# Kernel optimization log

Measured on AMD Instinct MI355X. Metric: run time of the kernel, lower is better.

The kernel has to match this reference:

```python
import jax, jax.numpy as jnp
from jax import lax

D_MODEL = 1024
BATCH = 1
SEQ = 16384
DEPTH = 4

CHUNK = 64
MEM_LEN = 256
D_MIX = D_MODEL
HEAD_DIM = 64
SSM_WIDTH = D_MIX // 2
SSM_HEADS = SSM_WIDTH // HEAD_DIM
SSM_GROUPS = 2
SSM_STATE = 128
CONV_WIDTH = 4
CONV_DIM = SSM_WIDTH + 2 * SSM_GROUPS * SSM_STATE
SSM_IN = CONV_DIM + SSM_WIDTH + SSM_HEADS
RWKV_WIDTH = D_MIX // 4
RWKV_HEADS = RWKV_WIDTH // HEAD_DIM
DECAY_LORA = 64
AAA_LORA = 64
RWKV_IN = 4 * RWKV_WIDTH + DECAY_LORA + AAA_LORA
XATTN_WIDTH = D_MIX - SSM_WIDTH - RWKV_WIDTH
XATTN_HEADS = XATTN_WIDTH // HEAD_DIM
XATTN_IN = 2 * XATTN_WIDTH
IN_WIDTH = SSM_IN + RWKV_IN + XATTN_IN
NORM_EPS = 1e-6
LNX_EPS = 64e-5
L2_EPS = 1e-12


def rmsnorm(x, w):
    xf = x.astype(jnp.float32)
    y = xf * lax.rsqrt(jnp.mean(xf * xf, axis=-1, keepdims=True) + NORM_EPS)
    return (y * w.astype(jnp.float32)).astype(x.dtype)


def causal_dwconv(u, w, b):
    L = u.shape[1]
    up = jnp.pad(u, ((0, 0), (CONV_WIDTH - 1, 0), (0, 0)))
    out = b
    for j in range(CONV_WIDTH):
        out = out + up[:, j:j + L, :] * w[j]
    return out


def ssd_chunked(xs, dt, A, Bg, Cg):
    b, l, h, p = xs.shape
    g, n = Bg.shape[2], Bg.shape[3]
    nc = l // CHUNK
    rep = h // g
    Bh = jnp.repeat(Bg, rep, axis=2).reshape(b, nc, CHUNK, h, n)
    Ch = jnp.repeat(Cg, rep, axis=2).reshape(b, nc, CHUNK, h, n)
    xdt = (xs * dt[..., None]).reshape(b, nc, CHUNK, h, p)
    a_cs = jnp.cumsum((dt * A).reshape(b, nc, CHUNK, h), axis=2)
    seg = a_cs[:, :, :, None, :] - a_cs[:, :, None, :, :]
    causal = jnp.tril(jnp.ones((CHUNK, CHUNK), dtype=bool))[None, None, :, :, None]
    decay_qs = jnp.exp(jnp.where(causal, seg, -jnp.inf))
    scores = jnp.einsum('bcqhn,bcshn->bcqsh', Ch, Bh) * decay_qs
    y_diag = jnp.einsum('bcqsh,bcshp->bcqhp', scores, xdt)
    decay_to_end = jnp.exp(a_cs[:, :, -1:, :] - a_cs)
    states = jnp.einsum('bcqhn,bcqhp->bchpn', Bh * decay_to_end[..., None], xdt)
    chunk_decay = jnp.exp(a_cs[:, :, -1, :])

    def step(carry, inp):
        st, dec = inp
        return carry * dec[:, :, None, None] + st, carry

    init = jnp.zeros((b, h, p, n), jnp.float32)
    _, prev = lax.scan(step, init, (jnp.moveaxis(states, 1, 0), jnp.moveaxis(chunk_decay, 1, 0)))
    prev = jnp.moveaxis(prev, 0, 1)
    y_off = jnp.einsum('bcqhn,bchpn->bcqhp', Ch * jnp.exp(a_cs)[..., None], prev)
    return (y_diag + y_off).reshape(b, l, h, p)


def mamba2_group(u, conv_w, conv_b, dt_bias, a_log, d_skip, norm_w):
    b, l, _ = u.shape
    xbc = jax.nn.silu(causal_dwconv(u[..., :CONV_DIM], conv_w, conv_b)).astype(jnp.float32)
    z = u[..., CONV_DIM:CONV_DIM + SSM_WIDTH].astype(jnp.float32)
    dt_raw = u[..., CONV_DIM + SSM_WIDTH:].astype(jnp.float32)
    xs = xbc[..., :SSM_WIDTH].reshape(b, l, SSM_HEADS, HEAD_DIM)
    Bg = xbc[..., SSM_WIDTH:SSM_WIDTH + SSM_GROUPS * SSM_STATE].reshape(b, l, SSM_GROUPS, SSM_STATE)
    Cg = xbc[..., SSM_WIDTH + SSM_GROUPS * SSM_STATE:].reshape(b, l, SSM_GROUPS, SSM_STATE)
    dt = jax.nn.softplus(dt_raw + dt_bias.astype(jnp.float32))
    A = -jnp.exp(a_log.astype(jnp.float32))
    y = ssd_chunked(xs, dt, A, Bg, Cg) + d_skip.astype(jnp.float32)[:, None] * xs
    y = y.reshape(b, l, SSM_WIDTH) * jax.nn.silu(z)
    yg = y.reshape(b, l, SSM_GROUPS, SSM_WIDTH // SSM_GROUPS)
    yg = yg * lax.rsqrt(jnp.mean(yg * yg, axis=-1, keepdims=True) + NORM_EPS)
    y = yg.reshape(b, l, SSM_WIDTH) * norm_w.astype(jnp.float32)
    return y.astype(u.dtype)


def rwkv7_recurrence(r, w, k, v, a_vec, b_vec):
    b, l, h, d = r.shape

    def step(S, inp):
        r_t, w_t, k_t, v_t, a_t, b_t = inp
        sa = jnp.einsum('bhij,bhj->bhi', S, a_t)
        S = S * w_t[:, :, None, :] + sa[..., None] * b_t[:, :, None, :] + v_t[..., None] * k_t[:, :, None, :]
        return S, jnp.einsum('bhij,bhj->bhi', S, r_t)

    S0 = jnp.zeros((b, h, d, d), jnp.float32)
    xs = (jnp.moveaxis(r, 1, 0), jnp.moveaxis(w, 1, 0), jnp.moveaxis(k, 1, 0),
          jnp.moveaxis(v, 1, 0), jnp.moveaxis(a_vec, 1, 0), jnp.moveaxis(b_vec, 1, 0))
    _, ys = lax.scan(step, S0, xs)
    return jnp.moveaxis(ys, 0, 1)


def rwkv7_group(u, mu, w0, w2, a0, a2, k_k, k_a, r_k, lnx_w, lnx_b):
    b, l, _ = u.shape
    prev = jnp.pad(u, ((0, 0), (1, 0), (0, 0)))[:, :l, :]
    us = (u + (prev - u) * mu).astype(jnp.float32)
    W = RWKV_WIDTH
    r, k, v, g = us[..., :W], us[..., W:2 * W], us[..., 2 * W:3 * W], us[..., 3 * W:4 * W]
    w_lat = us[..., 4 * W:4 * W + DECAY_LORA]
    a_lat = us[..., 4 * W + DECAY_LORA:]
    w_log = -jax.nn.softplus(-(w0.astype(jnp.float32) + jnp.tanh(w_lat) @ w2.astype(jnp.float32))) - 0.5
    decay = jnp.exp(-jnp.exp(w_log))
    a = jax.nn.sigmoid(a0.astype(jnp.float32) + a_lat @ a2.astype(jnp.float32))
    kk = (k * k_k.astype(jnp.float32)).reshape(b, l, RWKV_HEADS, HEAD_DIM)
    kk = kk / jnp.maximum(jnp.sqrt(jnp.sum(kk * kk, axis=-1, keepdims=True)), L2_EPS)
    k = k * (1.0 + (a - 1.0) * k_a.astype(jnp.float32))
    hs = lambda t: t.reshape(b, l, RWKV_HEADS, HEAD_DIM)
    rh, kh, vh, ah = hs(r), hs(k), hs(v), hs(a)
    y = rwkv7_recurrence(rh, hs(decay), kh, vh, -kk, kk * ah)
    mean = jnp.mean(y, axis=-1, keepdims=True)
    var = jnp.mean(jnp.square(y - mean), axis=-1, keepdims=True)
    y = (y - mean) * lax.rsqrt(var + LNX_EPS)
    y = y * lnx_w.astype(jnp.float32).reshape(RWKV_HEADS, HEAD_DIM) \
        + lnx_b.astype(jnp.float32).reshape(RWKV_HEADS, HEAD_DIM)
    bonus = jnp.sum(rh * kh * r_k.astype(jnp.float32), axis=-1, keepdims=True) * vh
    y = (y + bonus).reshape(b, l, W) * jax.nn.silu(g)
    return y.astype(u.dtype)


def memory_xattn_group(u, mem_k, mem_v):
    b, l, _ = u.shape
    q = u[..., :XATTN_WIDTH].reshape(b, l, XATTN_HEADS, HEAD_DIM)
    g = u[..., XATTN_WIDTH:]
    s = jnp.einsum('blhd,bmhd->bhlm', q.astype(jnp.float32), mem_k.astype(jnp.float32)) * (HEAD_DIM ** -0.5)
    p = jax.nn.softmax(s, axis=-1)
    o = jnp.einsum('bhlm,bmhd->blhd', p, mem_v.astype(jnp.float32)).reshape(b, l, XATTN_WIDTH)
    return (o * jax.nn.silu(g.astype(jnp.float32))).astype(u.dtype)


def setup_inputs(seed: int = 0) -> dict:
    key = jax.random.key(seed)
    ks = jax.random.split(key, 24)
    f32 = jnp.float32
    nrm = lambda k, shape, scale: jax.random.normal(k, shape, f32) * scale
    dt = jnp.exp(jax.random.uniform(ks[8], (DEPTH, SSM_HEADS), f32)
                 * (jnp.log(0.1) - jnp.log(0.001)) + jnp.log(0.001))
    return {
        "x": nrm(ks[0], (BATCH, SEQ, D_MODEL), 1.0),
        "mem": nrm(ks[1], (BATCH, MEM_LEN, D_MODEL), 1.0),
        "mem_norm_w": 1.0 + nrm(ks[2], (D_MODEL,), 0.02),
        "w_mem_kv": nrm(ks[3], (D_MODEL, 2 * XATTN_WIDTH), D_MODEL ** -0.5),
        "pre_norm_w": 1.0 + nrm(ks[4], (DEPTH, D_MODEL), 0.02),
        "w_in": nrm(ks[5], (DEPTH, D_MODEL, IN_WIDTH), D_MODEL ** -0.5),
        "conv_w": nrm(ks[6], (DEPTH, CONV_WIDTH, CONV_DIM), 0.5),
        "conv_b": nrm(ks[7], (DEPTH, CONV_DIM), 0.02),
        "dt_bias": dt + jnp.log(-jnp.expm1(-dt)),
        "a_log": jnp.log(jax.random.uniform(ks[9], (DEPTH, SSM_HEADS), f32, 1.0, 16.0)),
        "d_skip": 1.0 + nrm(ks[10], (DEPTH, SSM_HEADS), 0.1),
        "ssm_norm_w": 1.0 + nrm(ks[11], (DEPTH, SSM_WIDTH), 0.02),
        "shift_mu": jax.random.uniform(ks[12], (DEPTH, RWKV_IN), f32),
        "w0": jax.random.uniform(ks[13], (DEPTH, RWKV_WIDTH), f32, -4.0, 1.0),
        "w2": nrm(ks[14], (DEPTH, DECAY_LORA, RWKV_WIDTH), 0.1),
        "a0": nrm(ks[15], (DEPTH, RWKV_WIDTH), 0.1),
        "a2": nrm(ks[16], (DEPTH, AAA_LORA, RWKV_WIDTH), 0.3 * AAA_LORA ** -0.5),
        "k_k": 0.85 + nrm(ks[17], (DEPTH, RWKV_WIDTH), 0.02),
        "k_a": 1.0 + nrm(ks[18], (DEPTH, RWKV_WIDTH), 0.02),
        "r_k": nrm(ks[19], (DEPTH, RWKV_HEADS, HEAD_DIM), 0.1),
        "lnx_w": 1.0 + nrm(ks[20], (DEPTH, RWKV_WIDTH), 0.02),
        "lnx_b": nrm(ks[21], (DEPTH, RWKV_WIDTH), 0.02),
        "w_out": nrm(ks[22], (DEPTH, D_MIX, D_MODEL), D_MIX ** -0.5),
        "post_norm_w": 1.0 + nrm(ks[23], (DEPTH, D_MODEL), 0.02),
    }


def reference(x, mem, mem_norm_w, w_mem_kv, pre_norm_w, w_in, conv_w, conv_b, dt_bias, a_log,
              d_skip, ssm_norm_w, shift_mu, w0, w2, a0, a2, k_k, k_a, r_k, lnx_w, lnx_b,
              w_out, post_norm_w):
    b = mem.shape[0]
    kv = rmsnorm(mem, mem_norm_w) @ w_mem_kv
    mem_k = kv[..., :XATTN_WIDTH].reshape(b, MEM_LEN, XATTN_HEADS, HEAD_DIM)
    mem_v = kv[..., XATTN_WIDTH:].reshape(b, MEM_LEN, XATTN_HEADS, HEAD_DIM)
    for i in range(DEPTH):
        h = rmsnorm(x, pre_norm_w[i])
        u = h @ w_in[i]
        y_ssm = mamba2_group(u[..., :SSM_IN], conv_w[i], conv_b[i], dt_bias[i], a_log[i],
                             d_skip[i], ssm_norm_w[i])
        y_rwkv = rwkv7_group(u[..., SSM_IN:SSM_IN + RWKV_IN], shift_mu[i], w0[i], w2[i], a0[i],
                             a2[i], k_k[i], k_a[i], r_k[i], lnx_w[i], lnx_b[i])
        y_mem = memory_xattn_group(u[..., SSM_IN + RWKV_IN:], mem_k, mem_v)
        y = jnp.concatenate([y_ssm, y_rwkv, y_mem], axis=-1)
        x = x + rmsnorm(y @ w_out[i], post_norm_w[i])
    return x
```

## Files before the change

### kernel.hip

```cpp
#include <hip/hip_runtime.h>
#include <cstdio>
#include <cstdint>

__device__ __forceinline__ int otid() { int t = threadIdx.x; asm volatile("" : "+v"(t)); return t; }
namespace pg8 {
#define PG8_LAS __attribute__((address_space(3)))
typedef unsigned short bf16_t;
typedef short bf16x8 __attribute__((ext_vector_type(8)));
typedef float f32x4 __attribute__((ext_vector_type(4)));
typedef unsigned u32x4 __attribute__((ext_vector_type(4)));
constexpr int BM = 256, BK = 64, HALF = 128, HTB = HALF * BK * 2  , STAGE_BYTES = 8 * HTB, NXCD = 8, WGM = 8;

__host__ __device__ __forceinline__ int lds_byte(int r, int c) { const int st = (r >> 4) * 2 + (c >> 5), rr = r & 15, cc = c & 31, ob = rr * 64 + cc * 2; return st * 1024 + (ob ^ (((ob >> 9) & 1) << 5)); }
__host__ __device__ __forceinline__ void stage_rc(int b, int& R, int& C) { const int st = b / 1024, sb = b % 1024, swz = sb ^ (((sb >> 9) & 1) << 5); R = (st >> 1) * 16 + swz / 64; C = (st & 1) * 32 + (swz % 64) / 2; }
__host__ __device__ __forceinline__ int perm32(int rho) { const int n = rho >> 4, i = rho & 15; return 8 * (i >> 2) + 4 * n + (i & 3); }

struct Unit { int pm, pn; };
struct Gemm { const bf16_t* A; const bf16_t* Bt; int M, N, K; };

struct StaticOrder {
    int nM, nN, nwg, G, c;
    __host__ __device__ void init(int M, int N, int G_, int c_) { nM = M / BM; nN = N / BM; nwg = nM * nN; G = G_; c = c_; }
    __host__ __device__ bool next(int i, Unit& u) const {
        const long L = (long)i * G + c; if (L >= nwg) return false;
// ... 148 lines not shown
#undef PG8_SA
#undef PG8_SB
#undef PG8_STAGE
#undef PG8_LDA
#undef PG8_LDB
#undef PG8_MMA
#undef PG8_WAIT_V
#undef PG8_WAIT_L
#undef PG8_BAR
#undef PG8_SCHED
}
}

constexpr int M = 16384, D = 1024, DEPTH = 4, NU = 3328, NWIN = 3208, NCHUNK = 256;
constexpr int MEM_LEN = 256;
constexpr int C_XS = 0, C_B = 512, C_C = 768, C_Z = 1024, C_R = 1536, C_K = 1792, C_V = 2048, C_G = 2304, C_WL = 2560, C_AL = 2624, C_DT = 2688, C_Q = 2816, C_GX = 3072;
constexpr float NORM_EPS = 1e-6f, LNX_EPS = 64e-5f;

#define LAS __attribute__((address_space(3)))
#define GAS __attribute__((address_space(1)))
typedef unsigned short bf16;
typedef short bf16x8 __attribute__((ext_vector_type(8)));
typedef float f32x4 __attribute__((ext_vector_type(4)));

typedef __bf16 bf16v2_t __attribute__((ext_vector_type(2)));
__device__ __forceinline__ unsigned cvt2bf(float lo, float hi) { bf16v2_t v; v[0] = (__bf16)lo; v[1] = (__bf16)hi; return __builtin_bit_cast(unsigned, v); }
__device__ __forceinline__ unsigned f2bf(float f) { return cvt2bf(f, 0.f) & 0xffffu; }
__device__ __forceinline__ float bf2f(unsigned b) { return __uint_as_float(b << 16); }
__device__ __forceinline__ float us2f(short s) { return bf2f((unsigned)(unsigned short)s); }
typedef unsigned u32x2 __attribute__((ext_vector_type(2)));
typedef unsigned u32x4v __attribute__((ext_vector_type(4)));
// ... 94 lines not shown
constexpr size_t WS_CTL = 0, WS_WIN = 1 * MiB, WS_WOUT = 27 * MiB, WS_KV = 35 * MiB, WS_H = 36 * MiB, WS_U = 68 * MiB, WS_R = 172 * MiB, WS_END = 256 * MiB;
constexpr size_t WS_W2T = WS_KV + 256 * 1024;
constexpr size_t WS_ST = WS_R, WS_CD = WS_R + 32 * MiB, WS_BS = WS_CD + 65536;
constexpr size_t WS_Q1 = WS_R + 34 * MiB, WS_Y0 = WS_R + 42 * MiB, WS_PCT = WS_R + 50 * MiB, WS_GC = WS_R + 58 * MiB, WS_S0 = WS_R + 66 * MiB, WS_PGT = WS_R + 74 * MiB, WS_GG = WS_R + 75 * MiB;
static_assert(WS_GG + 64 * 8192 <= WS_END && WS_BS + (size_t)16384 * 16 <= WS_Q1, "ws map");


constexpr size_t WS_PB = 128 * 1024;
constexpr int PB_PRENW = 1024, PB_CONVW = 5120, PB_CONVB = 21504, PB_DTB = 25600, PB_ALOG = 25632, PB_DSKIP = 25664, PB_SSMNW = 25728, PB_MU = 27776, PB_W0 = 32384, PB_W2 = 33408,
              PB_A0 = 98944, PB_A2 = 99968, PB_KK = 165504, PB_KA = 166528, PB_RK = 167552, PB_LNW = 168576, PB_LNB = 169600, PB_POSTNW = 170624, PB_END = 174720;
static_assert(WS_PB + (size_t)PB_END * 4 <= 1 * MiB, "blob inside the control MiB");
#define PBP(P, off) ((const float*)((P).ws + WS_PB) + (off))
__device__ __forceinline__ int win_src_col(int n) {
    if (n < 1536) return n;
    if (n < 2560) return n + 8;
    if (n < 2816) { const int j = n - 2560; if (j < 64) return 2568 + j; if (j < 128) return 2632 + (j - 64); if (j < 136) return 1536 + (j - 128); return -1; }
    return n - 120;
}
template <bool WIN>
__device__ __forceinline__ void transpose_tile(const float* src, int src_ld, bf16* dst, int K, int n0, int k0, LAS float* scr) {
    const int tid = otid(), kk = tid >> 3, ng = tid & 7;
    const int sc = WIN ? win_src_col(n0 + ng * 8) : (n0 + ng * 8);
    f32x4 v0 = (f32x4){0.f, 0.f, 0.f, 0.f}, v1 = v0;
    { const float* sp = src + (size_t)(k0 + kk) * src_ld + (sc >= 0 ? sc : 0); const f32x4 a0 = *(const f32x4*)sp, a1 = *(const f32x4*)(sp + 4); if (sc >= 0) { v0 = a0; v1 = a1; } }
    BAR_LDS();
#pragma unroll
    for (int j = 0; j < 4; ++j) { scr[(ng * 8 + j) * 65 + kk] = v0[j]; scr[(ng * 8 + 4 + j) * 65 + kk] = v1[j]; }
    BAR_LDS();
    const int n = tid >> 3, kg = tid & 7; float o[8];
#pragma unroll
    for (int j = 0; j < 8; ++j) o[j] = scr[n * 65 + kg * 8 + j];
    *(bf16x8*)(dst + (size_t)(n0 + n) * K + k0 + kg * 8) = pack8(o);
// ... 337 lines not shown
        for (int pb = 0; pb < 4; ++pb) { const int p = pb * 16 + quad * 4; const f32x4 nw = *(const LAS f32x4*)(nwS + hh * 64 + p);
            *(u32x2*)(Y + (size_t)(t0 + q) * D + h * 64 + p) = pack4(y[qb][pb][0] * rstd * nw[0], y[qb][pb][1] * rstd * nw[1], y[qb][pb][2] * rstd * nw[2], y[qb][pb][3] * rstd * nw[3]); } }
    BAR_LDS();
    }
#undef S3_COL
#undef S3_RAW
}

constexpr int RW_AT = 0, RW_RT = 9216, RW_KT = 18432, RW_BT = 27648, RW_VT = 36864, RW_KHT = 46080, RW_BHT = 55296, RW_X1T = 64512, RW_X2T = 73728,
              RW_MAK = 82944, RW_MRK = 92160, RW_MRB = 101376, RW_MAB = 110592, RW_TOT = 128000, RW_WC = 130048, RW_AAF = 130304, RW_END = 146688;
constexpr int RW_RHS2 = RW_KT;
constexpr int RW_LATW = RW_X1T, RW_LATA = RW_X2T, RW_W2T = RW_MAK, RW_A2T = RW_MRK, RW_AWF = RW_MAB;
constexpr int RW_MOFF = RW_AAF, RW_TB = RW_AAF + 9216, RW_RPT = RW_MAK;
__device__ __forceinline__ float tanh_f(float x) { return 1.f - 2.f * __builtin_amdgcn_rcpf(1.f + __expf(2.f * x)); }

__device__ __forceinline__ void stage_rwkv_p1(const Params& P, int l, LAS unsigned char* lds, int pi) {
    const int tid = otid(), lane = tid & 63, wave = __builtin_amdgcn_readfirstlane(tid >> 6), quad = lane >> 4, l15 = lane & 15;
    const int c = pi >> 2, h = pi & 3, t0 = c * 64;
    LAS bf16* At = (LAS bf16*)(lds + RW_AT); LAS bf16* Rt = (LAS bf16*)(lds + RW_RT); LAS bf16* Kt = (LAS bf16*)(lds + RW_KT); LAS bf16* Bt = (LAS bf16*)(lds + RW_BT);
    LAS bf16* VT = (LAS bf16*)(lds + RW_VT); LAS bf16* KhT = (LAS bf16*)(lds + RW_KHT); LAS bf16* BhT = (LAS bf16*)(lds + RW_BHT);
    LAS bf16* X1T = (LAS bf16*)(lds + RW_X1T); LAS bf16* X2T = (LAS bf16*)(lds + RW_X2T);
    LAS bf16* Mak = (LAS bf16*)(lds + RW_MAK); LAS bf16* Mrk = (LAS bf16*)(lds + RW_MRK); LAS bf16* Mrb = (LAS bf16*)(lds + RW_MRB);
    LAS float* Mab = (LAS float*)(lds + RW_MAB); LAS float* RHS2 = (LAS float*)(lds + RW_RHS2);
    LAS float* tot = (LAS float*)(lds + RW_TOT); LAS float* wCs = (LAS float*)(lds + RW_WC); LAS float* aaF = (LAS float*)(lds + RW_AAF); LAS float* awF = (LAS float*)(lds + RW_AWF);
    LAS bf16* latw = (LAS bf16*)(lds + RW_LATW); LAS bf16* lata = (LAS bf16*)(lds + RW_LATA); LAS bf16* w2T = (LAS bf16*)(lds + RW_W2T); LAS bf16* a2T = (LAS bf16*)(lds + RW_A2T);
    LAS bf16* Moff = (LAS bf16*)(lds + RW_MOFF); LAS bf16* Tb = (LAS bf16*)(lds + RW_TB);
    const bf16* U = (const bf16*)(P.ws + WS_U);
    const float* mu = PBP(P, PB_MU) + (size_t)l * 1152;
    const bf16* ucr = U + (size_t)(t0 + (tid >> 3)) * NU + h * 64 + (tid & 7) * 8;
    const bf16x8 cr = *(const bf16x8*)(ucr + C_R), ck = *(const bf16x8*)(ucr + C_K), cv = *(const bf16x8*)(ucr + C_V);
    const bool hasp = t0 + (tid >> 3) > 0; const bf16* upr = hasp ? ucr - NU : ucr;
    bf16x8 pr = *(const bf16x8*)(upr + C_R), pk = *(const bf16x8*)(upr + C_K), pv = *(const bf16x8*)(upr + C_V);
    if (!hasp) { pr = (bf16x8){0, 0, 0, 0, 0, 0, 0, 0}; pk = pr; pv = pr; }
    {   const int t = tid >> 3, jg = tid & 7, tg = t0 + t;
        const bf16* uc = U + (size_t)tg * NU + C_WL + jg * 8;
        const bf16x8 cw = *(const bf16x8*)uc, ca = *(const bf16x8*)(uc + 64);
        const bf16* up_ = tg > 0 ? uc - NU : uc;
        bf16x8 pw = *(const bf16x8*)up_, pa = *(const bf16x8*)(up_ + 64);
        if (tg == 0) { pw = (bf16x8){0, 0, 0, 0, 0, 0, 0, 0}; pa = pw; }
        float ow[8], oa[8];
#pragma unroll
        for (int jj = 0; jj < 8; ++jj) { const int j = jg * 8 + jj;
            const float cv = us2f(cw[jj]), pv = us2f(pw[jj]); ow[jj] = tanh_f(cv + (pv - cv) * mu[1024 + j]);
            const float cv2 = us2f(ca[jj]), pv2 = us2f(pa[jj]); oa[jj] = cv2 + (pv2 - cv2) * mu[1088 + j]; }
        *(LAS bf16x8*)(latw + t * 72 + jg * 8) = pack8(ow); *(LAS bf16x8*)(lata + t * 72 + jg * 8) = pack8(oa);
        const bf16* wt = (const bf16*)(P.ws + WS_W2T) + (size_t)((l * 4 + h) * 64 + t) * 64 + jg * 8;
        *(LAS bf16x8*)(w2T + t * 72 + jg * 8) = *(const bf16x8*)wt; *(LAS bf16x8*)(a2T + t * 72 + jg * 8) = *(const bf16x8*)(wt + 65536);
    }
    BAR_LDS();
    {   const int tb = wave & 3; const bool isA = wave >= 4;
        const LAS bf16* Am = isA ? lata : latw; const LAS bf16* Bm = isA ? a2T : w2T; LAS float* Of = isA ? aaF : awF; const int ofs = isA ? 64 : 68;
#pragma unroll
        for (int cb = 0; cb < 4; ++cb) { f32x4 acc = (f32x4){0.f, 0.f, 0.f, 0.f};
#pragma unroll
            for (int ks = 0; ks < 2; ++ks) acc = MFMA16(ld_frag(Am, 72, tb * 16, ks * 32, lane), ld_frag(Bm, 72, cb * 16, ks * 32, lane), acc);
#pragma unroll
            for (int r = 0; r < 4; ++r) Of[(tb * 16 + quad * 4 + r) * ofs + cb * 16 + l15] = acc[r]; }
    }
    BAR_LDS();
    {   const int t = tid >> 3, cg = tid & 7, tg = t0 + t, ch0 = cg * 8, gch = h * 64 + ch0;
        float rr[8], k2[8], vv[8], kkn[8], aS[8], lw[8], Lc[8];
        float ss = 0.f, bsum = 0.f;
        float cmr[8], cmk[8], cmv[8], cw0[8], ca0[8], ckk[8], cka[8], crk[8];
#pragma unroll
        for (int q4 = 0; q4 < 2; ++q4) { const int pc4 = l * 256 + gch + q4 * 4;
            const f32x4 m0 = *(const f32x4*)(mu + gch + q4 * 4), m1 = *(const f32x4*)(mu + 256 + gch + q4 * 4), m2 = *(const f32x4*)(mu + 512 + gch + q4 * 4);
            const f32x4 c0 = *(const f32x4*)(PBP(P, PB_W0) + pc4), c1 = *(const f32x4*)(PBP(P, PB_A0) + pc4), c2 = *(const f32x4*)(PBP(P, PB_KK) + pc4), c3 = *(const f32x4*)(PBP(P, PB_KA) + pc4), c4 = *(const f32x4*)(PBP(P, PB_RK) + pc4);
#pragma unroll
            for (int e = 0; e < 4; ++e) { cmr[q4 * 4 + e] = m0[e]; cmk[q4 * 4 + e] = m1[e]; cmv[q4 * 4 + e] = m2[e]; cw0[q4 * 4 + e] = c0[e]; ca0[q4 * 4 + e] = c1[e]; ckk[q4 * 4 + e] = c2[e]; cka[q4 * 4 + e] = c3[e]; crk[q4 * 4 + e] = c4[e]; } }
#pragma unroll
        for (int jj = 0; jj < 8; ++jj) {
            float a_ = us2f(cr[jj]), b_ = us2f(pr[jj]); const float r = a_ + (b_ - a_) * cmr[jj];
            a_ = us2f(ck[jj]); b_ = us2f(pk[jj]); const float k = a_ + (b_ - a_) * cmk[jj];
            a_ = us2f(cv[jj]); b_ = us2f(pv[jj]); const float v = a_ + (b_ - a_) * cmv[jj];
            const float aw = awF[t * 68 + ch0 + jj] + cw0[jj], aa = aaF[t * 64 + ch0 + jj] + ca0[jj];
            lw[jj] = -0.60653066f * sigmoid_f(aw); const float a = sigmoid_f(aa);
            const float kr = k * ckk[jj]; ss += kr * kr; kkn[jj] = kr;
            k2[jj] = k * (1.f + (a - 1.f) * cka[jj]); aS[jj] = a; rr[jj] = r; vv[jj] = v;
            bsum += r * k2[jj] * crk[jj]; Lc[jj] = lw[jj]; }
#pragma unroll
        for (int o = 1; o < 8; o <<= 1) { ss += __shfl_xor(ss, o); bsum += __shfl_xor(bsum, o); }
        const float inv = 1.f / fmaxf(sqrtf(ss), 1e-12f);
        if (cg == 0) ((float*)(P.ws + WS_BS))[(size_t)tg * 4 + h] = bsum;
#pragma unroll
        for (int o = 8; o < 64; o <<= 1)
#pragma unroll
            for (int jj = 0; jj < 8; ++jj) { const float tmp = __shfl_up(Lc[jj], o); if (lane >= o) Lc[jj] += tmp; }
        if ((lane >> 3) == 7) {
#pragma unroll
            for (int jj = 0; jj < 8; ++jj) tot[wave * 64 + ch0 + jj] = Lc[jj]; }
        BAR_LDS();
        float oA[8], oR[8], oK[8], oB[8];
#pragma unroll
        for (int jj = 0; jj < 8; ++jj) { float base = 0.f, LC = 0.f;
// ... 75 lines not shown
            for (int cb = 0; cb < 4; ++cb) { const int rb = half * 2 + rbi; f32x4 acc = (f32x4){0.f, 0.f, 0.f, 0.f};
#pragma unroll
                for (int ks = 0; ks < 2; ++ks) acc = MFMA16(ld_frag(A1, 72, rb * 16, ks * 32, lane), ld_frag(B1, 72, cb * 16, ks * 32, lane), acc);
                if (mat == 1 || mat == 3) {
#pragma unroll
                    for (int ks = 0; ks < 2; ++ks) acc = MFMA16(ld_frag(A2, 72, rb * 16, ks * 32, lane), ld_frag(B2, 72, cb * 16, ks * 32, lane), acc); }
                const int r0 = rb * 16 + quad * 4, cl = cb * 16 + l15;
                if (mat == 0) { const u32x2 rt = *(const LAS u32x2*)(Rt + cl * 72 + r0);
                    *(u32x2*)(Q1g + cl * 64 + r0) = pack4(acc[0] + bf2f(rt.x & 0xffffu), acc[1] + bf2f(rt.x >> 16), acc[2] + bf2f(rt.y & 0xffffu), acc[3] + bf2f(rt.y >> 16)); }
                else if (mat == 1) *(u32x2*)(Y0g + cl * 64 + r0) = pack4(acc[0], acc[1], acc[2], acc[3]);
                else if (mat == 2) { const float wc = wCs[cl];
                    *(u32x2*)(PcTg + cl * 64 + r0) = pack4(acc[0] + (r0 == cl ? wc : 0.f), acc[1] + (r0 + 1 == cl ? wc : 0.f), acc[2] + (r0 + 2 == cl ? wc : 0.f), acc[3] + (r0 + 3 == cl ? wc : 0.f)); }
                else *(u32x2*)(Gcg + ((cb * 64 + lane) * 4 + rb) * 4) = pack4(acc[0], acc[1], acc[2], acc[3]); }
    }
    BAR_LDS();
}

constexpr int CH_PT = 0, CH_SB = 8 * 9216, CH_END = CH_SB + 8 * 2304;
__device__ __forceinline__ void chain_step(f32x4 (&acc)[4], const LAS bf16* PTs, LAS bf16* Sb, const u32x4v (&gf)[2], bool withG, int lane) {
    const int quad = lane >> 4, l15 = lane & 15;
#pragma unroll
    for (int jb = 0; jb < 4; ++jb) *(LAS u32x2*)(Sb + l15 * 72 + jb * 16 + quad * 4) = pack4(acc[jb][0], acc[jb][1], acc[jb][2], acc[jb][3]);
    asm volatile("s_waitcnt lgkmcnt(0)" ::: "memory");
    const bf16x8 b0 = ld_frag(Sb, 72, 0, 0, lane), b1 = ld_frag(Sb, 72, 0, 32, lane);
#pragma unroll
    for (int jb = 0; jb < 4; ++jb) { f32x4 n = (f32x4){0.f, 0.f, 0.f, 0.f};
        if (withG) { const unsigned g0 = gf[jb >> 1][(jb & 1) * 2], g1 = gf[jb >> 1][(jb & 1) * 2 + 1]; n = (f32x4){bf2f(g0 & 0xffffu), bf2f(g0 >> 16), bf2f(g1 & 0xffffu), bf2f(g1 >> 16)}; }
        n = MFMA16(ld_frag(PTs, 72, jb * 16, 0, lane), b0, n); n = MFMA16(ld_frag(PTs, 72, jb * 16, 32, lane), b1, n);
        acc[jb] = n; }
    asm volatile("s_waitcnt lgkmcnt(0)" ::: "memory");
// ... 80 lines not shown
    const int tl = tb * 16 + l15, tg = c * 64 + tl;
    const bf16* qp = Q1g + tl * 64 + quad * 8;
    const bf16x8 q0 = *(const bf16x8*)qp, q1 = *(const bf16x8*)(qp + 32);
    f32x4 y[4];
    u32x2 vc[4], vp[4], gc[4], gp[4];
    const bf16* uc = U + (size_t)tg * NU + h * 64 + quad * 4;
#pragma unroll
    for (int ib = 0; ib < 4; ++ib) {
        const u32x2 y0 = *(const u32x2*)(Y0g + tl * 64 + ib * 16 + quad * 4);
        y[ib] = (f32x4){bf2f(y0.x & 0xffffu), bf2f(y0.x >> 16), bf2f(y0.y & 0xffffu), bf2f(y0.y >> 16)};
        vc[ib] = *(const u32x2*)(uc + C_V + ib * 16); gc[ib] = *(const u32x2*)(uc + C_G + ib * 16);
        const bf16* up_ = tg > 0 ? uc - NU : uc;
        vp[ib] = *(const u32x2*)(up_ + C_V + ib * 16); gp[ib] = *(const u32x2*)(up_ + C_G + ib * 16);
        if (tg == 0) { vp[ib] = (u32x2){0u, 0u}; gp[ib] = (u32x2){0u, 0u}; } }
    const float bs = ((const float*)(P.ws + WS_BS))[(size_t)tg * 4 + h];
#pragma unroll
    for (int ib = 0; ib < 4; ++ib) { const bf16* sp = S0g + (ib * 16 + l15) * 64 + quad * 8;
        y[ib] = MFMA16(*(const bf16x8*)sp, q0, y[ib]); y[ib] = MFMA16(*(const bf16x8*)(sp + 32), q1, y[ib]); }
    float s = 0.f;
#pragma unroll
    for (int ib = 0; ib < 4; ++ib) s += (y[ib][0] + y[ib][1]) + (y[ib][2] + y[ib][3]);
    s += __shfl_xor(s, 16); s += __shfl_xor(s, 32);
    const float mean = s * (1.f / 64.f);
    float q = 0.f;
#pragma unroll
    for (int ib = 0; ib < 4; ++ib)
#pragma unroll
        for (int r = 0; r < 4; ++r) { const float d = y[ib][r] - mean; q += d * d; }
    q += __shfl_xor(q, 16); q += __shfl_xor(q, 32);
    const float rstd = rsqrtf(q * (1.f / 64.f) + LNX_EPS);
    const float* mu = PBP(P, PB_MU) + (size_t)l * 1152;
#pragma unroll
    for (int ib = 0; ib < 4; ++ib) { const int chn = h * 64 + ib * 16 + quad * 4, pc = l * 256 + chn;
        float o[4];
#pragma unroll
        for (int r = 0; r < 4; ++r) {
            const unsigned wv = r < 2 ? vc[ib].x : vc[ib].y, wvp = r < 2 ? vp[ib].x : vp[ib].y, wg = r < 2 ? gc[ib].x : gc[ib].y, wgp = r < 2 ? gp[ib].x : gp[ib].y;
            const float cv = bf2f((r & 1) ? (wv >> 16) : (wv & 0xffffu)), pv = bf2f((r & 1) ? (wvp >> 16) : (wvp & 0xffffu));
            const float cg = bf2f((r & 1) ? (wg >> 16) : (wg & 0xffffu)), pg = bf2f((r & 1) ? (wgp >> 16) : (wgp & 0xffffu));
            const float v = cv + (pv - cv) * mu[512 + chn + r], g = cg + (pg - cg) * mu[768 + chn + r];
            const float yn = (y[ib][r] - mean) * rstd * PBP(P, PB_LNW)[pc + r] + PBP(P, PB_LNB)[pc + r];
            o[r] = (yn + bs * v) * silu_f(g); }
        *(u32x2*)(Y + (size_t)tg * D + 512 + chn) = pack4(o[0], o[1], o[2], o[3]); }
}

constexpr int NT = 512;
constexpr int DUP_SUB = -1;
constexpr int REP_XA = 1, REP_S1 = 1, REP_P1 = 1, REP_OUT = 1, REP_SS3 = 1, REP_CMP = 1, REP_Y = 1;
constexpr int LDS_BYTES = 147456, MISC_OFF = LDS_BYTES - 256;
constexpr int CW_BAR = 4096;
static_assert(XA_LDS <= MISC_OFF && S3_LDS + 11264 <= MISC_OFF && S1_LDS + 10240 <= MISC_OFF && RW_END <= MISC_OFF && CH_END <= MISC_OFF && pg8::STAGE_BYTES <= MISC_OFF, "LDS map");

__global__ void __launch_bounds__(NT, 2) mega_fwd(Params P) {
    extern __shared__ __attribute__((aligned(16))) unsigned char lds_raw[];
    LAS unsigned char* lds_base = (LAS unsigned char*)lds_raw;
    volatile LAS unsigned* MISC = (volatile LAS unsigned*)(lds_base + MISC_OFF);
    const int tid = otid(), wave = __builtin_amdgcn_readfirstlane(tid >> 6), G = gridDim.x, bx = blockIdx.x;
    if (tid < 64) MISC[tid] = 0u;
    __syncthreads();
    XcdBarrier bar = xcd_barrier_post((unsigned*)(P.ws + WS_CTL) + CW_BAR, MISC + 8);
    {
        LAS unsigned char* lds = lds_base; const int gw = bx * 8 + wave, NGW = G * 8;
        stage_blob(P, bx * NT + tid, G * NT);
        for (int it = bx; it < N_PREP_ITEMS; it += G) stage_prep_weights(P, lds, it);
        for (int m = bx; m < MEM_LEN; m += G) stage_memkv(P, lds, m);
        for (int m = gw; m < M; m += NGW) prenorm_row(P.x + (size_t)m * D, P.pre_norm_w, (bf16*)(P.ws + WS_H) + (size_t)m * D, tid & 63);
        xcd_barrier(bar);
    }
    constexpr int PER = 7 + (DUP_SUB >= 0 ? 1 : 0), NPH = 1 + DEPTH * PER;
#pragma unroll 1
    for (int ph = 1; ph < NPH; ++ph) {
        Params Q;
        {   uintptr_t w_ = (uintptr_t)P.ws, o_ = (uintptr_t)P.out, x_ = (uintptr_t)P.x;
            asm volatile("" : "+s"(w_), "+s"(o_), "+s"(x_));
            Q.ws = (unsigned char*)(GAS unsigned char*)w_; Q.out = (float*)(GAS float*)o_; Q.x = (const float*)(GAS const float*)x_; }
        unsigned lds_a = (unsigned)(uintptr_t)lds_base; asm volatile("" : "+s"(lds_a)); LAS unsigned char* lds = (LAS unsigned char*)(uintptr_t)lds_a;
        int bx = blockIdx.x, G = gridDim.x; asm volatile("" : "+s"(bx), "+s"(G));
        const int tid = otid(), wave = __builtin_amdgcn_readfirstlane(tid >> 6), gw = bx * 8 + wave, NGW = G * 8;
        const int l = (ph - 1) / PER, s_ = (ph - 1) % PER, sub = (DUP_SUB >= 0 && s_ > DUP_SUB) ? s_ - 1 : s_;
        if (sub == 0) {
            pg8::Gemm g{(const bf16*)(Q.ws + WS_H), (const bf16*)(Q.ws + WS_WIN) + (size_t)l * NU * D, M, NU, D};
            pg8::StaticOrder S; S.init(M, NU, G, bx);
            pg8::EpiBf16 E{(bf16*)(Q.ws + WS_U), NU};
            pg8::gemm_phase<pg8::EpiBf16, pg8::StaticOrder, true, true>(lds, g, S, E);
        } else if (sub == 1) {
            for (int r_ = 0; r_ < REP_XA; ++r_) for (int it = bx; it < (M / 256) * 4; it += G) stage_xattn(Q, lds, it);
            for (int r_ = 0; r_ < REP_S1; ++r_) stage_ssd_s1(Q, l, lds, bx, G, NCHUNK * 2);
            for (int r_ = 0; r_ < REP_P1; ++r_) for (int it = bx; it < NCHUNK * 4; it += G) stage_rwkv_p1(Q, l, lds, it);
        } else if (sub == 2) {
            if (bx < 64) for (int r_ = 0; r_ < REP_CMP; ++r_) stage_rwkv_compose(Q, lds, bx);
            else for (int it = bx - 64; it < 512; it += G - 64) stage_ssd_scan(Q, lds, it);
        } else if (sub == 3) {
            if (bx < 64) for (int r_ = 0; r_ < REP_OUT; ++r_) stage_rwkv_chain(Q, lds, bx);
            else for (int r_ = 0; r_ < REP_SS3; ++r_) stage_ssd_s3(Q, l, lds, bx - 64, G - 64, NCHUNK * 2);
        } else if (sub == 4) {
            for (int r_ = 0; r_ < REP_Y; ++r_) for (int wt = gw; wt < NCHUNK * 4 * 4; wt += NGW) stage_rwkv_y(Q, l, wt, tid & 63);
        } else if (sub == 5) {
            pg8::Gemm g{(const bf16*)(Q.ws + WS_H), (const bf16*)(Q.ws + WS_WOUT) + (size_t)l * D * D, M, D, D};
            pg8::StaticOrder S; S.init(M, D, G, bx);
            pg8::EpiBf16 E{(bf16*)(Q.ws + WS_U), D};
            pg8::gemm_phase<pg8::EpiBf16, pg8::StaticOrder, true, true>(lds, g, S, E);
        } else {
            const float* xin = l == 0 ? Q.x : Q.out;
// ... 28 lines not shown
```

Measured before the change: 1.730 ms.

## Split input GEMM into aligned main GEMM plus skinny tail; pipeline RWKV p1 loads

The w_in columns are reordered so the first 3072 columns form an exact multiple of the 256-wide GEMM tile. The remaining 144 low-rank and dt columns go to a separate skinny MFMA pass with double-buffered LDS, which avoids computing a padded 13th tile column. stage_rwkv_p1 becomes a persistent strided loop: it prefetches the next item's low-rank inputs, keeps the weight fragments in registers, and hoists per-channel constants. The RWKV output stage also hoists its mu and LayerNorm parameters into registers. Costs are more register pressure, an extra pass after the main GEMM, and the assumption that the grid size keeps the head index constant across the strided loop.

```diff
diff --git a/kernel.hip b/kernel.hip
--- a/kernel.hip
+++ b/kernel.hip
@@ -186,7 +186,8 @@
 
 constexpr int M = 16384, D = 1024, DEPTH = 4, NU = 3328, NWIN = 3208, NCHUNK = 256;
 constexpr int MEM_LEN = 256;
-constexpr int C_XS = 0, C_B = 512, C_C = 768, C_Z = 1024, C_R = 1536, C_K = 1792, C_V = 2048, C_G = 2304, C_WL = 2560, C_AL = 2624, C_DT = 2688, C_Q = 2816, C_GX = 3072;
+constexpr int C_XS = 0, C_B = 512, C_C = 768, C_Z = 1024, C_R = 1536, C_K = 1792, C_V = 2048, C_G = 2304, C_Q = 2560, C_GX = 2816, C_WL = 3072, C_AL = 3136, C_DT = 3200;
+constexpr int NMAIN = 3072, NSK = 144;
 constexpr float NORM_EPS = 1e-6f, LNX_EPS = 64e-5f;
 
 #define LAS __attribute__((address_space(3)))
@@ -311,8 +312,8 @@
 __device__ __forceinline__ int win_src_col(int n) {
     if (n < 1536) return n;
     if (n < 2560) return n + 8;
-    if (n < 2816) { const int j = n - 2560; if (j < 64) return 2568 + j; if (j < 128) return 2632 + (j - 64); if (j < 136) return 1536 + (j - 128); return -1; }
-    return n - 120;
+    if (n < 3072) return n + 136;
+    const int j = n - 3072; if (j < 64) return 2568 + j; if (j < 128) return 2632 + (j - 64); if (j < 136) return 1536 + (j - 128); return -1;
 }
 template <bool WIN>
 __device__ __forceinline__ void transpose_tile(const float* src, int src_ld, bf16* dst, int K, int n0, int k0, LAS float* scr) {
@@ -680,9 +681,9 @@
 constexpr int RW_MOFF = RW_AAF, RW_TB = RW_AAF + 9216, RW_RPT = RW_MAK;
 __device__ __forceinline__ float tanh_f(float x) { return 1.f - 2.f * __builtin_amdgcn_rcpf(1.f + __expf(2.f * x)); }
 
-__device__ __forceinline__ void stage_rwkv_p1(const Params& P, int l, LAS unsigned char* lds, int pi) {
+__device__ __forceinline__ void stage_rwkv_p1(const Params& P, int l, LAS unsigned char* lds, int first, int stride, int end) {
     const int tid = otid(), lane = tid & 63, wave = __builtin_amdgcn_readfirstlane(tid >> 6), quad = lane >> 4, l15 = lane & 15;
-    const int c = pi >> 2, h = pi & 3, t0 = c * 64;
+    const int h = first & 3;
     LAS bf16* At = (LAS bf16*)(lds + RW_AT); LAS bf16* Rt = (LAS bf16*)(lds + RW_RT); LAS bf16* Kt = (LAS bf16*)(lds + RW_KT); LAS bf16* Bt = (LAS bf16*)(lds + RW_BT);
     LAS bf16* VT = (LAS bf16*)(lds + RW_VT); LAS bf16* KhT = (LAS bf16*)(lds + RW_KHT); LAS bf16* BhT = (LAS bf16*)(lds + RW_BHT);
     LAS bf16* X1T = (LAS bf16*)(lds + RW_X1T); LAS bf16* X2T = (LAS bf16*)(lds + RW_X2T);
@@ -693,25 +694,34 @@
     LAS bf16* Moff = (LAS bf16*)(lds + RW_MOFF); LAS bf16* Tb = (LAS bf16*)(lds + RW_TB);
     const bf16* U = (const bf16*)(P.ws + WS_U);
     const float* mu = PBP(P, PB_MU) + (size_t)l * 1152;
-    const bf16* ucr = U + (size_t)(t0 + (tid >> 3)) * NU + h * 64 + (tid & 7) * 8;
-    const bf16x8 cr = *(const bf16x8*)(ucr + C_R), ck = *(const bf16x8*)(ucr + C_K), cv = *(const bf16x8*)(ucr + C_V);
-    const bool hasp = t0 + (tid >> 3) > 0; const bf16* upr = hasp ? ucr - NU : ucr;
-    bf16x8 pr = *(const bf16x8*)(upr + C_R), pk = *(const bf16x8*)(upr + C_K), pv = *(const bf16x8*)(upr + C_V);
-    if (!hasp) { pr = (bf16x8){0, 0, 0, 0, 0, 0, 0, 0}; pk = pr; pv = pr; }
+    bf16x8 cr, ck, cv, pr, pk, pv, cw, ca, pw, pa;
+#define P1_ISSUE_A(pi_) do { const int tg_ = ((pi_) >> 2) * 64 + (tid >> 3); const bf16* uc_ = U + (size_t)tg_ * NU + C_WL + (tid & 7) * 8; const bf16* up2_ = tg_ > 0 ? uc_ - NU : uc_; \
+        cw = *(const bf16x8*)uc_; ca = *(const bf16x8*)(uc_ + 64); pw = *(const bf16x8*)up2_; pa = *(const bf16x8*)(up2_ + 64); } while (0)
+#define P1_ISSUE_B(pi_) do { const int tg_ = ((pi_) >> 2) * 64 + (tid >> 3); const bf16* ucr_ = U + (size_t)tg_ * NU + h * 64 + (tid & 7) * 8; const bf16* upr_ = tg_ > 0 ? ucr_ - NU : ucr_; \
+        cr = *(const bf16x8*)(ucr_ + C_R); ck = *(const bf16x8*)(ucr_ + C_K); cv = *(const bf16x8*)(ucr_ + C_V); pr = *(const bf16x8*)(upr_ + C_R); pk = *(const bf16x8*)(upr_ + C_K); pv = *(const bf16x8*)(upr_ + C_V); } while (0)
+    P1_ISSUE_A(first);
+    const bf16* wt = (const bf16*)(P.ws + WS_W2T) + (size_t)((l * 4 + h) * 64 + (tid >> 3)) * 64 + (tid & 7) * 8;
+    const bf16x8 w2i = *(const bf16x8*)wt, a2i = *(const bf16x8*)(wt + 65536);
+    for (int pi = first; pi < end; pi += stride) {
+    const int tid = otid(), lane = tid & 63, quad = lane >> 4, l15 = lane & 15;
+    const int c = pi >> 2, t0 = c * 64;
+    P1_ISSUE_B(pi);
+    f32x4 muw[2], mua[2], kc[8][2];
+#pragma unroll
+    for (int q4 = 0; q4 < 2; ++q4) { const int gch4 = h * 64 + (tid & 7) * 8 + q4 * 4, pc4 = l * 256 + gch4;
+        muw[q4] = *(const f32x4*)(mu + 1024 + (tid & 7) * 8 + q4 * 4); mua[q4] = *(const f32x4*)(mu + 1088 + (tid & 7) * 8 + q4 * 4);
+        kc[0][q4] = *(const f32x4*)(mu + gch4); kc[1][q4] = *(const f32x4*)(mu + 256 + gch4); kc[2][q4] = *(const f32x4*)(mu + 512 + gch4);
+        kc[3][q4] = *(const f32x4*)(PBP(P, PB_W0) + pc4); kc[4][q4] = *(const f32x4*)(PBP(P, PB_A0) + pc4); kc[5][q4] = *(const f32x4*)(PBP(P, PB_KK) + pc4);
+        kc[6][q4] = *(const f32x4*)(PBP(P, PB_KA) + pc4); kc[7][q4] = *(const f32x4*)(PBP(P, PB_RK) + pc4); }
     {   const int t = tid >> 3, jg = tid & 7, tg = t0 + t;
-        const bf16* uc = U + (size_t)tg * NU + C_WL + jg * 8;
-        const bf16x8 cw = *(const bf16x8*)uc, ca = *(const bf16x8*)(uc + 64);
-        const bf16* up_ = tg > 0 ? uc - NU : uc;
-        bf16x8 pw = *(const bf16x8*)up_, pa = *(const bf16x8*)(up_ + 64);
-        if (tg == 0) { pw = (bf16x8){0, 0, 0, 0, 0, 0, 0, 0}; pa = pw; }
+        if (tg == 0) { pw = (bf16x8){0, 0, 0, 0, 0, 0, 0, 0}; pa = pw; pr = pw; pk = pw; pv = pw; }
         float ow[8], oa[8];
 #pragma unroll
-        for (int jj = 0; jj < 8; ++jj) { const int j = jg * 8 + jj;
-            const float cv = us2f(cw[jj]), pv = us2f(pw[jj]); ow[jj] = tanh_f(cv + (pv - cv) * mu[1024 + j]);
-            const float cv2 = us2f(ca[jj]), pv2 = us2f(pa[jj]); oa[jj] = cv2 + (pv2 - cv2) * mu[1088 + j]; }
+        for (int jj = 0; jj < 8; ++jj) {
+            const float c1 = us2f(cw[jj]), p1 = us2f(pw[jj]); ow[jj] = tanh_f(c1 + (p1 - c1) * muw[jj >> 2][jj & 3]);
+            const float c2 = us2f(ca[jj]), p2 = us2f(pa[jj]); oa[jj] = c2 + (p2 - c2) * mua[jj >> 2][jj & 3]; }
         *(LAS bf16x8*)(latw + t * 72 + jg * 8) = pack8(ow); *(LAS bf16x8*)(lata + t * 72 + jg * 8) = pack8(oa);
-        const bf16* wt = (const bf16*)(P.ws + WS_W2T) + (size_t)((l * 4 + h) * 64 + t) * 64 + jg * 8;
-        *(LAS bf16x8*)(w2T + t * 72 + jg * 8) = *(const bf16x8*)wt; *(LAS bf16x8*)(a2T + t * 72 + jg * 8) = *(const bf16x8*)(wt + 65536);
+        *(LAS bf16x8*)(w2T + t * 72 + jg * 8) = w2i; *(LAS bf16x8*)(a2T + t * 72 + jg * 8) = a2i;
     }
     BAR_LDS();
     {   const int tb = wave & 3; const bool isA = wave >= 4;
@@ -727,23 +737,17 @@
     {   const int t = tid >> 3, cg = tid & 7, tg = t0 + t, ch0 = cg * 8, gch = h * 64 + ch0;
         float rr[8], k2[8], vv[8], kkn[8], aS[8], lw[8], Lc[8];
         float ss = 0.f, bsum = 0.f;
-        float cmr[8], cmk[8], cmv[8], cw0[8], ca0[8], ckk[8], cka[8], crk[8];
-#pragma unroll
-        for (int q4 = 0; q4 < 2; ++q4) { const int pc4 = l * 256 + gch + q4 * 4;
-            const f32x4 m0 = *(const f32x4*)(mu + gch + q4 * 4), m1 = *(const f32x4*)(mu + 256 + gch + q4 * 4), m2 = *(const f32x4*)(mu + 512 + gch + q4 * 4);
-            const f32x4 c0 = *(const f32x4*)(PBP(P, PB_W0) + pc4), c1 = *(const f32x4*)(PBP(P, PB_A0) + pc4), c2 = *(const f32x4*)(PBP(P, PB_KK) + pc4), c3 = *(const f32x4*)(PBP(P, PB_KA) + pc4), c4 = *(const f32x4*)(PBP(P, PB_RK) + pc4);
-#pragma unroll
-            for (int e = 0; e < 4; ++e) { cmr[q4 * 4 + e] = m0[e]; cmk[q4 * 4 + e] = m1[e]; cmv[q4 * 4 + e] = m2[e]; cw0[q4 * 4 + e] = c0[e]; ca0[q4 * 4 + e] = c1[e]; ckk[q4 * 4 + e] = c2[e]; cka[q4 * 4 + e] = c3[e]; crk[q4 * 4 + e] = c4[e]; } }
 #pragma unroll
         for (int jj = 0; jj < 8; ++jj) {
-            float a_ = us2f(cr[jj]), b_ = us2f(pr[jj]); const float r = a_ + (b_ - a_) * cmr[jj];
-            a_ = us2f(ck[jj]); b_ = us2f(pk[jj]); const float k = a_ + (b_ - a_) * cmk[jj];
-            a_ = us2f(cv[jj]); b_ = us2f(pv[jj]); const float v = a_ + (b_ - a_) * cmv[jj];
-            const float aw = awF[t * 68 + ch0 + jj] + cw0[jj], aa = aaF[t * 64 + ch0 + jj] + ca0[jj];
+            float a_ = us2f(cr[jj]), b_ = us2f(pr[jj]); const float r = a_ + (b_ - a_) * kc[0][jj >> 2][jj & 3];
+            a_ = us2f(ck[jj]); b_ = us2f(pk[jj]); const float k = a_ + (b_ - a_) * kc[1][jj >> 2][jj & 3];
+            a_ = us2f(cv[jj]); b_ = us2f(pv[jj]); const float v = a_ + (b_ - a_) * kc[2][jj >> 2][jj & 3];
+            const float aw = awF[t * 68 + ch0 + jj] + kc[3][jj >> 2][jj & 3], aa = aaF[t * 64 + ch0 + jj] + kc[4][jj >> 2][jj & 3];
             lw[jj] = -0.60653066f * sigmoid_f(aw); const float a = sigmoid_f(aa);
-            const float kr = k * ckk[jj]; ss += kr * kr; kkn[jj] = kr;
-            k2[jj] = k * (1.f + (a - 1.f) * cka[jj]); aS[jj] = a; rr[jj] = r; vv[jj] = v;
-            bsum += r * k2[jj] * crk[jj]; Lc[jj] = lw[jj]; }
+            const float kr = k * kc[5][jj >> 2][jj & 3]; ss += kr * kr; kkn[jj] = kr;
+            k2[jj] = k * (1.f + (a - 1.f) * kc[6][jj >> 2][jj & 3]); aS[jj] = a; rr[jj] = r; vv[jj] = v;
+            bsum += r * k2[jj] * kc[7][jj >> 2][jj & 3]; Lc[jj] = lw[jj]; }
+        { const int nx = pi + stride < end ? pi + stride : pi; P1_ISSUE_A(nx); }
 #pragma unroll
         for (int o = 1; o < 8; o <<= 1) { ss += __shfl_xor(ss, o); bsum += __shfl_xor(bsum, o); }
         const float inv = 1.f / fmaxf(sqrtf(ss), 1e-12f);
@@ -849,6 +853,9 @@
                 else *(u32x2*)(Gcg + ((cb * 64 + lane) * 4 + rb) * 4) = pack4(acc[0], acc[1], acc[2], acc[3]); }
     }
     BAR_LDS();
+    }
+#undef P1_ISSUE_A
+#undef P1_ISSUE_B
 }
 
 constexpr int CH_PT = 0, CH_SB = 8 * 9216, CH_END = CH_SB + 8 * 2304;
@@ -959,6 +966,11 @@
         vp[ib] = *(const u32x2*)(up_ + C_V + ib * 16); gp[ib] = *(const u32x2*)(up_ + C_G + ib * 16);
         if (tg == 0) { vp[ib] = (u32x2){0u, 0u}; gp[ib] = (u32x2){0u, 0u}; } }
     const float bs = ((const float*)(P.ws + WS_BS))[(size_t)tg * 4 + h];
+    const float* mu = PBP(P, PB_MU) + (size_t)l * 1152;
+    f32x4 muv[4], mug[4], lnw[4], lnb[4];
+#pragma unroll
+    for (int ib = 0; ib < 4; ++ib) { const int chn = h * 64 + ib * 16 + quad * 4;
+        muv[ib] = *(const f32x4*)(mu + 512 + chn); mug[ib] = *(const f32x4*)(mu + 768 + chn); lnw[ib] = *(const f32x4*)(PBP(P, PB_LNW) + l * 256 + chn); lnb[ib] = *(const f32x4*)(PBP(P, PB_LNB) + l * 256 + chn); }
 #pragma unroll
     for (int ib = 0; ib < 4; ++ib) { const bf16* sp = S0g + (ib * 16 + l15) * 64 + quad * 8;
         y[ib] = MFMA16(*(const bf16x8*)sp, q0, y[ib]); y[ib] = MFMA16(*(const bf16x8*)(sp + 32), q1, y[ib]); }
@@ -974,19 +986,60 @@
         for (int r = 0; r < 4; ++r) { const float d = y[ib][r] - mean; q += d * d; }
     q += __shfl_xor(q, 16); q += __shfl_xor(q, 32);
     const float rstd = rsqrtf(q * (1.f / 64.f) + LNX_EPS);
-    const float* mu = PBP(P, PB_MU) + (size_t)l * 1152;
-#pragma unroll
-    for (int ib = 0; ib < 4; ++ib) { const int chn = h * 64 + ib * 16 + quad * 4, pc = l * 256 + chn;
+#pragma unroll
+    for (int ib = 0; ib < 4; ++ib) { const int chn = h * 64 + ib * 16 + quad * 4;
         float o[4];
 #pragma unroll
         for (int r = 0; r < 4; ++r) {
             const unsigned wv = r < 2 ? vc[ib].x : vc[ib].y, wvp = r < 2 ? vp[ib].x : vp[ib].y, wg = r < 2 ? gc[ib].x : gc[ib].y, wgp = r < 2 ? gp[ib].x : gp[ib].y;
             const float cv = bf2f((r & 1) ? (wv >> 16) : (wv & 0xffffu)), pv = bf2f((r & 1) ? (wvp >> 16) : (wvp & 0xffffu));
             const float cg = bf2f((r & 1) ? (wg >> 16) : (wg & 0xffffu)), pg = bf2f((r & 1) ? (wgp >> 16) : (wgp & 0xffffu));
-            const float v = cv + (pv - cv) * mu[512 + chn + r], g = cg + (pg - cg) * mu[768 + chn + r];
-            const float yn = (y[ib][r] - mean) * rstd * PBP(P, PB_LNW)[pc + r] + PBP(P, PB_LNB)[pc + r];
+            const float v = cv + (pv - cv) * muv[ib][r], g = cg + (pg - cg) * mug[ib][r];
+            const float yn = (y[ib][r] - mean) * rstd * lnw[ib][r] + lnb[ib][r];
             o[r] = (yn + bs * v) * silu_f(g); }
         *(u32x2*)(Y + (size_t)tg * D + 512 + chn) = pack4(o[0], o[1], o[2], o[3]); }
+}
+
+constexpr int SK_KS = 128, SK_LD = 136, SK_BUF = NSK * SK_LD;
+constexpr int SK_LDS = 2 * SK_BUF * 2;
+__device__ __forceinline__ void stage_skinny(const Params& P, int l, LAS unsigned char* lds, int blk) {
+    const int tid = otid(), lane = tid & 63, wave = tid >> 6, quad = lane >> 4, l15 = lane & 15;
+    LAS bf16* Bs = (LAS bf16*)lds;
+    const bf16* H = (const bf16*)(P.ws + WS_H) + (size_t)(blk * 64 + (wave & 3) * 16 + l15) * D + quad * 8;
+    const bf16* W = (const bf16*)(P.ws + WS_WIN) + ((size_t)l * NU + NMAIN) * D;
+    const int ct0 = (wave >> 2) * 5, nct = (wave >> 2) ? 4 : 5;
+    f32x4 acc[5];
+#pragma unroll
+    for (int i = 0; i < 5; ++i) acc[i] = (f32x4){0.f, 0.f, 0.f, 0.f};
+    u32x4v bp[5]; bf16x8 af[4];
+#define SK_LOAD(s_) do { _Pragma("unroll") for (int i = 0; i < 5; ++i) { const int e = tid + i * 512; const int e2 = e < 2304 ? e : 2303; bp[i] = *(const u32x4v*)(W + (size_t)(e2 >> 4) * D + (s_) * SK_KS + (e2 & 15) * 8); } \
+        _Pragma("unroll") for (int ks = 0; ks < 4; ++ks) af[ks] = *(const bf16x8*)(H + (s_) * SK_KS + ks * 32); } while (0)
+#define SK_STORE(b_) do { _Pragma("unroll") for (int i = 0; i < 5; ++i) { const int e = tid + i * 512; if (e < 2304) *(LAS u32x4v*)(Bs + (b_) * SK_BUF + (e >> 4) * SK_LD + (e & 15) * 8) = bp[i]; } } while (0)
+    SK_LOAD(0);
+    SK_STORE(0);
+    bf16x8 ac[4];
+#pragma unroll
+    for (int ks = 0; ks < 4; ++ks) ac[ks] = af[ks];
+    BAR_LDS();
+    for (int s_ = 0; s_ < 8; ++s_) {
+        const int sn = s_ + 1 < 8 ? s_ + 1 : 7;
+        SK_LOAD(sn);
+        const LAS bf16* Bb = Bs + (s_ & 1) * SK_BUF;
+#pragma unroll
+        for (int i = 0; i < 5; ++i) if (i < nct) {
+#pragma unroll
+            for (int ks = 0; ks < 4; ++ks) acc[i] = MFMA16(ld_frag(Bb, SK_LD, (ct0 + i) * 16, ks * 32, lane), ac[ks], acc[i]); }
+        BAR_LDS();
+        SK_STORE((s_ + 1) & 1);
+#pragma unroll
+        for (int ks = 0; ks < 4; ++ks) ac[ks] = af[ks];
+        BAR_LDS();
+    }
+    bf16* Uo = (bf16*)(P.ws + WS_U) + (size_t)(blk * 64 + (wave & 3) * 16 + l15) * NU + NMAIN + quad * 4;
+#pragma unroll
+    for (int i = 0; i < 5; ++i) if (i < nct) *(u32x2*)(Uo + (ct0 + i) * 16) = pack4(acc[i][0], acc[i][1], acc[i][2], acc[i][3]);
+#undef SK_LOAD
+#undef SK_STORE
 }
 
 constexpr int NT = 512;
@@ -994,7 +1047,7 @@
 constexpr int REP_XA = 1, REP_S1 = 1, REP_P1 = 1, REP_OUT = 1, REP_SS3 = 1, REP_CMP = 1, REP_Y = 1;
 constexpr int LDS_BYTES = 147456, MISC_OFF = LDS_BYTES - 256;
 constexpr int CW_BAR = 4096;
-static_assert(XA_LDS <= MISC_OFF && S3_LDS + 11264 <= MISC_OFF && S1_LDS + 10240 <= MISC_OFF && RW_END <= MISC_OFF && CH_END <= MISC_OFF && pg8::STAGE_BYTES <= MISC_OFF, "LDS map");
+static_assert(XA_LDS <= MISC_OFF && S3_LDS + 11264 <= MISC_OFF && S1_LDS + 10240 <= MISC_OFF && RW_END <= MISC_OFF && CH_END <= MISC_OFF && SK_LDS <= MISC_OFF && pg8::STAGE_BYTES <= MISC_OFF, "LDS map");
 
 __global__ void __launch_bounds__(NT, 2) mega_fwd(Params P) {
     extern __shared__ __attribute__((aligned(16))) unsigned char lds_raw[];
@@ -1024,14 +1077,15 @@
         const int tid = otid(), wave = __builtin_amdgcn_readfirstlane(tid >> 6), gw = bx * 8 + wave, NGW = G * 8;
         const int l = (ph - 1) / PER, s_ = (ph - 1) % PER, sub = (DUP_SUB >= 0 && s_ > DUP_SUB) ? s_ - 1 : s_;
         if (sub == 0) {
-            pg8::Gemm g{(const bf16*)(Q.ws + WS_H), (const bf16*)(Q.ws + WS_WIN) + (size_t)l * NU * D, M, NU, D};
-            pg8::StaticOrder S; S.init(M, NU, G, bx);
+            pg8::Gemm g{(const bf16*)(Q.ws + WS_H), (const bf16*)(Q.ws + WS_WIN) + (size_t)l * NU * D, M, NMAIN, D};
+            pg8::StaticOrder S; S.init(M, NMAIN, G, bx);
             pg8::EpiBf16 E{(bf16*)(Q.ws + WS_U), NU};
             pg8::gemm_phase<pg8::EpiBf16, pg8::StaticOrder, true, true>(lds, g, S, E);
+            for (int it = bx; it < M / 64; it += G) stage_skinny(Q, l, lds, it);
         } else if (sub == 1) {
             for (int r_ = 0; r_ < REP_XA; ++r_) for (int it = bx; it < (M / 256) * 4; it += G) stage_xattn(Q, lds, it);
             for (int r_ = 0; r_ < REP_S1; ++r_) stage_ssd_s1(Q, l, lds, bx, G, NCHUNK * 2);
-            for (int r_ = 0; r_ < REP_P1; ++r_) for (int it = bx; it < NCHUNK * 4; it += G) stage_rwkv_p1(Q, l, lds, it);
+            for (int r_ = 0; r_ < REP_P1; ++r_) stage_rwkv_p1(Q, l, lds, bx, G, NCHUNK * 4);
         } else if (sub == 2) {
             if (bx < 64) for (int r_ = 0; r_ < REP_CMP; ++r_) stage_rwkv_compose(Q, lds, bx);
             else for (int it = bx - 64; it < 512; it += G - 64) stage_ssd_scan(Q, lds, it);
```

New measurement: 1.692 ms. 1.02x faster.
